# Kernel optimization log

Measured on AMD Instinct MI355X. Metric: run time of the kernel, lower is better.

The kernel has to match this reference:

```python
"""Hybrid bidirectional encoder layer (DEPTH layers, parallel head groups).

Per layer (sandwich RMSNorm around every sub-layer, macaron FFN pair):
  h = x + 1/2 * Post1(SwiGLU_1(Pre1(x)))
  h = h + Post2(W_out[ Norm_A(NA(.)) | Norm_B(SG(.)) | Norm_M(MemXAttn(.)) ])
  h = h + 1/2 * Post3(SwiGLU_2(Pre3(h)))
  h = FinalNorm(h)
All three token mixers read the same normalised input through ONE combined
input projection whose columns are partitioned among the head groups:
  A: 2-D neighbourhood attention on the (ROWS x GRID_W) token grid, window
     min(8, ROWS) x 16 clamped at borders, learned per-head 2-D relative bias.
  B: chunked gMLP spatial gating, u * (W_s LN(v) + b), chunks of 128 positions,
     full (bidirectional) 128x128 W_s per group.
  M: cross-attention (4 heads) into 256 memory tokens.
Inputs: x (BATCH, SEQ, D_MODEL), mem (BATCH, 256, D_MODEL), per-layer weights
stacked along a leading DEPTH axis. Output: (BATCH, SEQ, D_MODEL).
"""
import jax, jax.numpy as jnp
from jax import lax

D_MODEL = 2048
BATCH = 4
SEQ = 4096
DEPTH = 1

GRID_W = 64
N_MEM = 256
HEAD_DIM = 128
NA_HEADS = 8
NA_WIN_ROWS = 8
NA_WIN_COLS = 16
SG_GROUPS = 4
SG_CHUNK = 128
MEM_HEADS = 4
D_NA = NA_HEADS * HEAD_DIM
D_SG = SG_GROUPS * HEAD_DIM
D_MEM = MEM_HEADS * HEAD_DIM
D_MIX = D_NA + D_SG + D_MEM
D_IN = 3 * D_NA + 2 * D_SG + D_MEM
D_FF = 5632
EPS = 1e-6
NEG_INF = -1e30


def _rmsnorm(x, g):
    xf = x.astype(jnp.float32)
    y = xf * lax.rsqrt(jnp.mean(xf * xf, axis=-1, keepdims=True) + EPS)
    return (y * g.astype(jnp.float32)).astype(x.dtype)


def _layernorm(x, g, b):
    xf = x.astype(jnp.float32)
    mu = jnp.mean(xf, axis=-1, keepdims=True)
    var = jnp.mean(jnp.square(xf - mu), axis=-1, keepdims=True)
    y = (xf - mu) * lax.rsqrt(var + EPS)
    return (y * g.astype(jnp.float32) + b.astype(jnp.float32)).astype(x.dtype)


def _swiglu(x, w_gate_up, w_down):
    gu = x @ w_gate_up
    g, u = jnp.split(gu, 2, axis=-1)
    return (jax.nn.silu(g) * u) @ w_down


def _neighbourhood_attention(q, k, v, rpb):
    B, T, H, Dh = q.shape
    rows = T // GRID_W
    kh = min(NA_WIN_ROWS, rows)
    qg = q.reshape(B, rows, GRID_W, H, Dh)
    kg = k.reshape(B, rows, GRID_W, H, Dh)
    vg = v.reshape(B, rows, GRID_W, H, Dh)
    r = jnp.arange(rows)
    row_start = jnp.clip(r - kh // 2, 0, rows - kh)
    key_rows = row_start[:, None] + jnp.arange(kh)[None, :]
    k_blk = kg[:, key_rows]
    v_blk = vg[:, key_rows]
    c = jnp.arange(GRID_W)
    col_start = jnp.clip(c - NA_WIN_COLS // 2, 0, GRID_W - NA_WIN_COLS)
    col_in = (c[None, :] >= col_start[:, None]) & (c[None, :] < col_start[:, None] + NA_WIN_COLS)
    dr = key_rows - r[:, None]
    dc = jnp.clip(c[None, :] - c[:, None], -(NA_WIN_COLS - 1), NA_WIN_COLS - 1)
    bias = rpb[:, dr[:, None, :, None] + (NA_WIN_ROWS - 1),
               dc[None, :, None, :] + (NA_WIN_COLS - 1)]
    scale = Dh ** -0.5
    s = jnp.einsum('brqhd,brikhd->bhrqik', qg, k_blk).astype(jnp.float32) * scale
    s = s + bias[None].astype(jnp.float32)
    s = jnp.where(col_in[None, None, None, :, None, :], s, NEG_INF)
    p = jax.nn.softmax(s.reshape(B, H, rows, GRID_W, kh * GRID_W), axis=-1)
    p = p.reshape(B, H, rows, GRID_W, kh, GRID_W).astype(v.dtype)
    o = jnp.einsum('bhrqik,brikhd->brqhd', p, v_blk)
    return o.reshape(B, T, H * Dh)


def _spatial_gating(z, ln_g, ln_b, w_s, b_s):
    B, T, _ = z.shape
    n = T // SG_CHUNK
    u, vv = jnp.split(z, 2, axis=-1)
    vv = vv.reshape(B, n, SG_CHUNK, SG_GROUPS, HEAD_DIM)
    vv = _layernorm(vv, ln_g, ln_b)
    mixed = jnp.einsum('gpq,bnqgc->bnpgc', w_s, vv) + b_s.T[None, None, :, :, None]
    return u * mixed.reshape(B, T, D_SG)


def _memory_attention(q, mem_n, w_mem_kv):
    B, M, _ = mem_n.shape
    kv = mem_n @ w_mem_kv
    km, vm = jnp.split(kv, 2, axis=-1)
    km = km.reshape(B, M, MEM_HEADS, HEAD_DIM)
    vm = vm.reshape(B, M, MEM_HEADS, HEAD_DIM)
    s = jnp.einsum('bthd,bmhd->bhtm', q, km).astype(jnp.float32) * (HEAD_DIM ** -0.5)
    p = jax.nn.softmax(s, axis=-1).astype(vm.dtype)
    o = jnp.einsum('bhtm,bmhd->bthd', p, vm)
    return o.reshape(q.shape[0], q.shape[1], D_MEM)


def _mixer(xn, mem_n, w_in, w_mem_kv, na_rpb, sg_ln_gain, sg_ln_bias, sg_w_spatial,
           sg_b_spatial, out_norm_na, out_norm_sg, out_norm_mem, w_out):
    B, T, _ = xn.shape
    proj = xn @ w_in
    q_na, k_na, v_na, z_sg, q_mem = jnp.split(
        proj, [D_NA, 2 * D_NA, 3 * D_NA, 3 * D_NA + 2 * D_SG], axis=-1)
    shp = (B, T, NA_HEADS, HEAD_DIM)
    y_na = _neighbourhood_attention(q_na.reshape(shp), k_na.reshape(shp), v_na.reshape(shp), na_rpb)
    y_sg = _spatial_gating(jax.nn.gelu(z_sg), sg_ln_gain, sg_ln_bias, sg_w_spatial, sg_b_spatial)
    y_mem = _memory_attention(q_mem.reshape(B, T, MEM_HEADS, HEAD_DIM), mem_n, w_mem_kv)
    y = jnp.concatenate([_rmsnorm(y_na, out_norm_na),
                         _rmsnorm(y_sg, out_norm_sg),
                         _rmsnorm(y_mem, out_norm_mem)], axis=-1)
    return y @ w_out


def setup_inputs(seed: int = 0) -> dict:
    key = jax.random.key(seed)
    ks = jax.random.split(key, 32)
    L = DEPTH

    def nrm(k, shape, scale):
        return jax.random.normal(k, shape, jnp.float32) * scale

    def gain(k, shape):
        return 1.0 + 0.05 * jax.random.normal(k, shape, jnp.float32)

    return {
        "x": nrm(ks[0], (BATCH, SEQ, D_MODEL), 1.0),
        "mem": nrm(ks[1], (BATCH, N_MEM, D_MODEL), 1.0),
        "ffn1_norm_pre": gain(ks[2], (L, D_MODEL)),
        "ffn1_w_gate_up": nrm(ks[3], (L, D_MODEL, 2 * D_FF), D_MODEL ** -0.5),
        "ffn1_w_down": nrm(ks[4], (L, D_FF, D_MODEL), D_FF ** -0.5),
        "ffn1_norm_post": gain(ks[5], (L, D_MODEL)),
        "mix_norm_pre": gain(ks[6], (L, D_MODEL)),
        "mem_norm": gain(ks[7], (L, D_MODEL)),
        "w_in": nrm(ks[8], (L, D_MODEL, D_IN), D_MODEL ** -0.5),
        "w_mem_kv": nrm(ks[9], (L, D_MODEL, 2 * D_MEM), D_MODEL ** -0.5),
        "na_rpb": nrm(ks[10], (L, NA_HEADS, 2 * NA_WIN_ROWS - 1, 2 * NA_WIN_COLS - 1), 0.1),
        "sg_ln_gain": gain(ks[11], (L, SG_GROUPS, HEAD_DIM)),
        "sg_ln_bias": nrm(ks[12], (L, SG_GROUPS, HEAD_DIM), 0.02),
        "sg_w_spatial": nrm(ks[13], (L, SG_GROUPS, SG_CHUNK, SG_CHUNK), SG_CHUNK ** -0.5),
        "sg_b_spatial": nrm(ks[14], (L, SG_GROUPS, SG_CHUNK), 0.02),
        "out_norm_na": gain(ks[15], (L, D_NA)),
        "out_norm_sg": gain(ks[16], (L, D_SG)),
        "out_norm_mem": gain(ks[17], (L, D_MEM)),
        "w_out": nrm(ks[18], (L, D_MIX, D_MODEL), D_MIX ** -0.5),
        "mix_norm_post": gain(ks[19], (L, D_MODEL)),
        "ffn2_norm_pre": gain(ks[20], (L, D_MODEL)),
        "ffn2_w_gate_up": nrm(ks[21], (L, D_MODEL, 2 * D_FF), D_MODEL ** -0.5),
        "ffn2_w_down": nrm(ks[22], (L, D_FF, D_MODEL), D_FF ** -0.5),
        "ffn2_norm_post": gain(ks[23], (L, D_MODEL)),
        "final_norm": gain(ks[24], (L, D_MODEL)),
    }


def reference(x, mem, ffn1_norm_pre, ffn1_w_gate_up, ffn1_w_down, ffn1_norm_post,
              mix_norm_pre, mem_norm, w_in, w_mem_kv, na_rpb, sg_ln_gain, sg_ln_bias,
              sg_w_spatial, sg_b_spatial, out_norm_na, out_norm_sg, out_norm_mem, w_out,
              mix_norm_post, ffn2_norm_pre, ffn2_w_gate_up, ffn2_w_down, ffn2_norm_post,
              final_norm):
    h = x
    for l in range(DEPTH):
        f = _swiglu(_rmsnorm(h, ffn1_norm_pre[l]), ffn1_w_gate_up[l], ffn1_w_down[l])
        h = h + 0.5 * _rmsnorm(f, ffn1_norm_post[l])
        xn = _rmsnorm(h, mix_norm_pre[l])
        mem_n = _rmsnorm(mem, mem_norm[l])
        m = _mixer(xn, mem_n, w_in[l], w_mem_kv[l], na_rpb[l], sg_ln_gain[l], sg_ln_bias[l],
                   sg_w_spatial[l], sg_b_spatial[l], out_norm_na[l], out_norm_sg[l],
                   out_norm_mem[l], w_out[l])
        h = h + _rmsnorm(m, mix_norm_post[l])
        f = _swiglu(_rmsnorm(h, ffn2_norm_pre[l]), ffn2_w_gate_up[l], ffn2_w_down[l])
        h = h + 0.5 * _rmsnorm(f, ffn2_norm_post[l])
        h = _rmsnorm(h, final_norm[l])
    return h
```

## Files before the change

kernel.hip:

```cpp
#include <hip/hip_runtime.h>
#include <hip/hip_cooperative_groups.h>
#include <cstdio>
namespace cg = cooperative_groups;

#ifndef MULTI_LAUNCH
#define MULTI_LAUNCH 0
#endif
#ifndef NAIVE_GEMM
#define NAIVE_GEMM 0
#endif
#ifndef NAIVE_P5
#define NAIVE_P5 0
#endif

#ifndef PROBE_PH
#define PROBE_PH (-1)
#define PROBE_N 0
#endif

#ifndef P5_REP_PRE
#define P5_REP_PRE 1
#define P5_REP_NA 1
#define P5_REP_MEM 1
#define P5_REP_SG 1
// ... 12 lines not shown
constexpr float QSCALE = 0.08838834764831845f * LOG2E;
constexpr int NPHASE = 12;
constexpr int LDS_BYTES = 156 * 1024;

constexpr size_t WS_WGU1 = 0;
constexpr size_t WS_WD1 = WS_WGU1 + (size_t)NGU * DM * 2;
constexpr size_t WS_WIN = WS_WD1 + (size_t)DM * DFF * 2;
constexpr size_t WS_WMKV = WS_WIN + (size_t)4608 * DM * 2;
constexpr size_t WS_WOUT = WS_WMKV + (size_t)1024 * DM * 2;
constexpr size_t WS_WGU2 = WS_WOUT + (size_t)DM * DM * 2;
constexpr size_t WS_WD2 = WS_WGU2 + (size_t)NGU * DM * 2;
constexpr size_t WS_WSB = WS_WD2 + (size_t)DM * DFF * 2;
constexpr size_t WS_MEMN = WS_WSB + (size_t)4 * 128 * 128 * 2;
constexpr size_t WS_KM = WS_MEMN + (size_t)1024 * DM * 2;
constexpr size_t WS_VMT = WS_KM + (size_t)1024 * 512 * 2;
constexpr size_t WS_XN = WS_VMT + (size_t)512 * 1024 * 2;
constexpr size_t WS_H = WS_XN + (size_t)MTOK * DM * 2;
constexpr size_t WS_PROJ = WS_H;
constexpr size_t WS_VT = WS_H + (size_t)MTOK * PROJ_LD * 2;
constexpr size_t WS_F = WS_H + (size_t)MTOK * DFF * 2;
constexpr size_t WS_END = WS_F + (size_t)MTOK * DM * 2;
static_assert(WS_VT + (size_t)1536 * VT_LD * 2 <= WS_F, "overlay");
constexpr size_t WS_BAR = WS_END;
constexpr size_t WS_TOTAL = WS_BAR + 16384;
static_assert(WS_TOTAL <= (size_t)536870912, "workspace");

__device__ __forceinline__ unsigned pk2(float lo, float hi) { unsigned r; asm("v_cvt_pk_bf16_f32 %0, %1, %2" : "=v"(r) : "v"(lo), "v"(hi)); return r; }
__device__ __forceinline__ float bflo(unsigned u) { return __uint_as_float(u << 16); }
__device__ __forceinline__ float bfhi(unsigned u) { return __uint_as_float(u & 0xffff0000u); }
__device__ __forceinline__ float bf1(bf16_t b) { return __uint_as_float(((unsigned)b) << 16); }
__device__ __forceinline__ float wave_sum(float v) {
#pragma unroll
    for (int o = 1; o < 64; o <<= 1) v += __shfl_xor(v, o);
    return v;
}
__device__ __forceinline__ float fexp2(float x) { return __builtin_amdgcn_exp2f(x); }
__device__ __forceinline__ float frcp(float x) { return __builtin_amdgcn_rcpf(x); }
__device__ __forceinline__ float gelu_tanh(float x) {
    const float t = x * (1.0f + 0.044715f * x * x);
    return x * frcp(1.0f + fexp2(t * (-2.0f * 0.7978845608028654f * LOG2E)));
}
__device__ __forceinline__ float silu_mul(float g, float u) { return g * frcp(1.0f + fexp2(g * (-LOG2E))) * u; }
__device__ __forceinline__ f32x4 mfma16(bf16x8 a, bf16x8 b, f32x4 c) { return __builtin_amdgcn_mfma_f32_16x16x32_bf16(a, b, c, 0, 0, 0); }

struct OutBf {
    bf16_t* base; int ld; int act; float sc;
    __device__ __forceinline__ f32x4 xf(f32x4 v) const {
// ... 8 lines not shown
    __device__ __forceinline__ void st8(int row, int col, f32x4 a, f32x4 b) const {
        a = xf(a); b = xf(b); u32x4 w; w.x = pk2(a.x, a.y); w.y = pk2(a.z, a.w); w.z = pk2(b.x, b.y); w.w = pk2(b.z, b.w);
        *(u32x4*)(base + (size_t)row * ld + col) = w;
    }
};
__device__ __forceinline__ OutBf p4_sel(int job, int pm, int pn, bf16_t* proj, bf16_t* vt, bf16_t* km, bf16_t* vmt) {
    OutBf o; o.act = 0; o.sc = 1.0f; o.base = proj; o.ld = PROJ_LD;
    if (job == 0) { if (pn < 4 || pn >= 10) o.sc = QSCALE; else if (pn >= 8) o.act = 1; }
    if (job == 1) { o.base = vt; o.ld = VT_LD; if (pm >= 4) o.act = 1; }
    if (job == 2) { o.base = km; o.ld = 512; }
    if (job == 3) { o.base = vmt; o.ld = 1024; }
    return o;
}

namespace pg8 {
constexpr int BM = 256, BK = 64, HALF = 128, HTB = HALF * BK * 2, STAGE_BYTES = 8 * HTB, NXCD = 8, WGM = 8;
__device__ __forceinline__ int lds_byte(int r, int c) { const int st = (r >> 4) * 2 + (c >> 5), rr = r & 15, cc = c & 31, ob = rr * 64 + cc * 2; return st * 1024 + (ob ^ (((ob >> 9) & 1) << 5)); }
__device__ __forceinline__ void stage_rc(int b, int& R, int& C) { const int st = b / 1024, sb = b % 1024, swz = sb ^ (((sb >> 9) & 1) << 5); R = (st >> 1) * 16 + swz / 64; C = (st & 1) * 32 + (swz % 64) / 2; }
__device__ __forceinline__ int perm32(int rho) { const int n = rho >> 4, i = rho & 15; return 8 * (i >> 2) + 4 * n + (i & 3); }

struct Unit { int pm, pn, job; const bf16_t* A; const bf16_t* B; };
struct GP {
    int K, G, c, mode, ld, nM0, nN0, total;
    bf16_t* out; const bf16_t *A0, *B0, *A1, *B1, *A2, *B2, *A3, *B3; bf16_t *proj, *vt, *km, *vmt;
};
__device__ __forceinline__ bool sched_next(int i, Unit& u, int G, int c, int total, int mode, int nM0, int nN0, const bf16_t* A0, const bf16_t* B0,
                                           const bf16_t* A1, const bf16_t* B1, const bf16_t* A2, const bf16_t* B2, const bf16_t* A3, const bf16_t* B3) {
    const int L = i * G + c; if (L >= total) return false;
    int job = 0, st = 0, nM = nM0, nN = nN0; const bf16_t* pa = A0; const bf16_t* pb = B0;
    if (mode == 2) {
        if (L >= 768) { job = 1; st = 768; nM = 6; nN = 64; pa = A1; pb = B1; }
        if (L >= 1152) { job = 2; st = 1152; nM = 4; nN = 2; pa = A2; pb = B2; }
        if (L >= 1160) { job = 3; st = 1160; nM = 2; nN = 4; pa = A3; pb = B3; }
    }
    int wgid = L - st; const int nwg = nM * nN;
    { const int q = nwg / NXCD, r = nwg % NXCD, xcd = wgid % NXCD, off = wgid / NXCD; wgid = (xcd < r ? xcd * (q + 1) : r * (q + 1) + (xcd - r) * q) + off; }
    const int nig = WGM * nN, gid = wgid / nig, fm = gid * WGM, gsz = (nM - fm) < WGM ? (nM - fm) : WGM;
    u.pm = fm + ((wgid % nig) % gsz); u.pn = (wgid % nig) / gsz; u.job = job; u.A = pa; u.B = pb; return true;
}
__device__ __forceinline__ void epilogue(const f32x4 (&acc)[2][2][4][2], const Unit& u, int wr, int wc, int fr, int fq, int mode, bf16_t* out, int ld, bf16_t* proj, bf16_t* vt, bf16_t* km, bf16_t* vmt) {
    const int row0 = u.pm * BM + wr * 64 + fr, cb = wc * 32 + 8 * fq;
    if (mode == 0) {
#pragma unroll
        for (int ai = 0; ai < 2; ++ai)
#pragma unroll
            for (int m = 0; m < 4; ++m) {
                const f32x4 g0 = acc[ai][0][m][0], g1 = acc[ai][0][m][1], u0 = acc[ai][1][m][0], u1 = acc[ai][1][m][1];
                u32x4 w;
                w.x = pk2(silu_mul(g0.x, u0.x), silu_mul(g0.y, u0.y)); w.y = pk2(silu_mul(g0.z, u0.z), silu_mul(g0.w, u0.w));
                w.z = pk2(silu_mul(g1.x, u1.x), silu_mul(g1.y, u1.y)); w.w = pk2(silu_mul(g1.z, u1.z), silu_mul(g1.w, u1.w));
                *(u32x4*)(out + (size_t)(row0 + ai * HALF + m * 16) * DFF + u.pn * 128 + cb) = w;
            }
    } else {
        OutBf o; o.base = out; o.ld = ld; o.act = 0; o.sc = 1.0f;
        if (mode == 2) o = p4_sel(u.job, u.pm, u.pn, proj, vt, km, vmt);
#pragma unroll
        for (int ai = 0; ai < 2; ++ai)
#pragma unroll
            for (int m = 0; m < 4; ++m)
#pragma unroll
                for (int bj = 0; bj < 2; ++bj)
                    o.st8(row0 + ai * HALF + m * 16, u.pn * BM + bj * HALF + cb, acc[ai][bj][m][0], acc[ai][bj][m][1]);
    }
}

__device__ __forceinline__ void gemm_phase(LAS unsigned char* lds, const GP p, const int tid) {
    const int K = p.K; const size_t tstep = (size_t)256 * K * 2;
#define SNEXT(i, u) sched_next(i, u, p.G, p.c, p.total, p.mode, p.nM0, p.nN0, p.A0, p.B0, p.A1, p.B1, p.A2, p.B2, p.A3, p.B3)
#define APTR(u) ((const char*)(u).A + (size_t)(u).pm * tstep)
#define BPTR(u) ((const char*)(u).B + (size_t)(u).pn * tstep)
    const int wid = __builtin_amdgcn_readfirstlane(tid >> 6), lane = tid & 63, wr = wid >> 2, wc = wid & 3, fr = lane & 15, fq = lane >> 4;
    const int nt = K / BK;
    unsigned voffA[2], voffB[2];
#pragma unroll
    for (int i = 0; i < 2; ++i) { int R, C; stage_rc(tid * 16 + i * 8192, R, C); const int Rb = (R & ~31) + perm32(R & 31);
        voffA[i] = (unsigned)(R * K + C) * 2u; voffB[i] = (unsigned)(Rb * K + C) * 2u; }
    const size_t kstep = (size_t)(BK * 2);
    const size_t hstep = (size_t)HALF * K * 2;
    const unsigned ldsw = (unsigned)wid * 1024u;
    const int aoff = lds_byte(wr * 64 + fr, fq * 8), boff = lds_byte(wc * 32 + fr, fq * 8);
#define PG8_SA(b, h) (((b) * 2 + (h)) * HTB)
#define PG8_SB(b, h) ((4 + (b) * 2 + (h)) * HTB)
#define PG8_STAGE(bufoff, gbase, voff) do { _Pragma("unroll") for (int _i = 0; _i < 2; ++_i) \
        __builtin_amdgcn_global_load_lds((const unsigned*)((const char*)(gbase) + (voff)[_i]), (LAS unsigned*)(lds + (bufoff) + ldsw + _i * 8192), 16, 0, 0); } while (0)
#define PG8_LDA(dst, b, h) do { _Pragma("unroll") for (int m = 0; m < 4; ++m) _Pragma("unroll") for (int k = 0; k < 2; ++k) dst[m][k] = *(const LAS bf16x8*)(lds + PG8_SA(b, h) + aoff + m * 2048 + k * 1024); } while (0)
// ... 20 lines not shown
    PG8_STAGE(PG8_SB(0, 0), cB, voffB); PG8_STAGE(PG8_SB(0, 1), cB + hstep, voffB); PG8_STAGE(PG8_SA(0, 0), cA, voffA); PG8_STAGE(PG8_SA(0, 1), cA + hstep, voffA);
    if (wr == 1) PG8_BAR;
    PG8_WAIT_V(2); PG8_BAR;
    PG8_STAGE(PG8_SB(1, 0), cB + kstep, voffB); PG8_STAGE(PG8_SA(1, 0), cA + kstep, voffA); PG8_STAGE(PG8_SB(1, 1), cB + hstep + kstep, voffB);
    PG8_WAIT_V(6); PG8_BAR;
    for (;;) {
        const bool has_next = SNEXT(ui + 1, nxt);
        const char* nA = has_next ? APTR(nxt) : cA; const char* nB = has_next ? BPTR(nxt) : cB;
        for (int t = 0; t < nt; t += 2) {
            const bool last = (t == nt - 2);
            const char* a1 = cA + (size_t)(t + 1) * kstep;
            const char* a2 = last ? nA : cA + (size_t)(t + 2) * kstep; const char* b2 = last ? nB : cB + (size_t)(t + 2) * kstep;
            const char* a3 = a2 + kstep; const char* b3 = b2 + kstep;
            PG8_LDB(B0, 0, 0); PG8_LDB(B1, 0, 1); PG8_SCHED; PG8_LDA(At, 0, 0); PG8_STAGE(PG8_SA(1, 1), a1 + hstep, voffA);
            PG8_WAIT_V(8); PG8_WAIT_L(0); PG8_BAR; PG8_MMA(0, 0, At, B0); PG8_MMA(0, 1, At, B1); PG8_BAR; PG8_SCHED;
            PG8_LDA(At, 0, 1); PG8_STAGE(PG8_SB(0, 0), b2, voffB); PG8_STAGE(PG8_SB(0, 1), b2 + hstep, voffB); PG8_STAGE(PG8_SA(0, 0), a2, voffA);
            PG8_WAIT_V(8); PG8_WAIT_L(0); PG8_BAR; PG8_MMA(1, 0, At, B0); PG8_MMA(1, 1, At, B1); PG8_BAR; PG8_SCHED;
            PG8_LDB(B0, 1, 0); PG8_LDB(B1, 1, 1); PG8_SCHED; PG8_LDA(At, 1, 0); PG8_STAGE(PG8_SA(0, 1), a2 + hstep, voffA);
            PG8_WAIT_V(8); PG8_WAIT_L(0); PG8_BAR; PG8_MMA(0, 0, At, B0); PG8_MMA(0, 1, At, B1); PG8_BAR; PG8_SCHED;
            PG8_LDA(At, 1, 1); PG8_STAGE(PG8_SB(1, 0), b3, voffB); PG8_STAGE(PG8_SB(1, 1), b3 + hstep, voffB); PG8_STAGE(PG8_SA(1, 0), a3, voffA);
            PG8_WAIT_V(8); PG8_WAIT_L(0); PG8_BAR; PG8_MMA(1, 0, At, B0); PG8_MMA(1, 1, At, B1); PG8_BAR; PG8_SCHED;
        }
        if (wr == 0) PG8_BAR;
        epilogue(acc, cur, wr, wc, fr, fq, p.mode, p.out, p.ld, p.proj, p.vt, p.km, p.vmt);
        if (!has_next) break;
#pragma unroll
        for (int a = 0; a < 2; ++a)
#pragma unroll
            for (int b = 0; b < 2; ++b)
#pragma unroll
                for (int m = 0; m < 4; ++m)
#pragma unroll
                    for (int n = 0; n < 2; ++n) acc[a][b][m][n] = (f32x4){0.f, 0.f, 0.f, 0.f};
        cur = nxt; cA = nA; cB = nB; ++ui;
        if (wr == 1) PG8_BAR;
    }
    PG8_WAIT_V(0);
    PG8_BAR;
#undef SNEXT
#undef APTR
#undef BPTR
#undef PG8_SA
#undef PG8_SB
#undef PG8_STAGE
#undef PG8_LDA
#undef PG8_LDB
#undef PG8_MMA
// ... 41 lines not shown
            for (int j = 0; j < 2; ++j) { g[i][j] = (f32x4){0.f, 0.f, 0.f, 0.f}; u[i][j] = (f32x4){0.f, 0.f, 0.f, 0.f}; }
        const bf16_t* ap = A + (size_t)(row0 + fr) * K + fq * 8; const bf16_t* bp = Wt + (size_t)(wrow + fr) * K + fq * 8;
        for (int k = 0; k < K; k += 32) {
            bf16x8 a[4], bg[2], bu[2];
#pragma unroll
            for (int i = 0; i < 4; ++i) a[i] = *(const bf16x8*)(ap + (size_t)i * 16 * K + k);
#pragma unroll
            for (int j = 0; j < 2; ++j) { bg[j] = *(const bf16x8*)(bp + (size_t)j * 16 * K + k); bu[j] = *(const bf16x8*)(bp + (size_t)(128 + j * 16) * K + k); }
#pragma unroll
            for (int i = 0; i < 4; ++i)
#pragma unroll
                for (int j = 0; j < 2; ++j) { g[i][j] = mfma16(bg[j], a[i], g[i][j]); u[i][j] = mfma16(bu[j], a[i], u[i][j]); }
        }
#pragma unroll
        for (int i = 0; i < 4; ++i)
#pragma unroll
            for (int j = 0; j < 2; ++j) {
                u32x2 w; w.x = pk2(silu_mul(g[i][j].x, u[i][j].x), silu_mul(g[i][j].y, u[i][j].y)); w.y = pk2(silu_mul(g[i][j].z, u[i][j].z), silu_mul(g[i][j].w, u[i][j].w));
                *(u32x2*)(H + (size_t)(row0 + i * 16 + fr) * DFF + h0 + j * 16 + fq * 4) = w;
            }
    }
}

__device__ __forceinline__ void transpose_item(const float* W, int K, int N, bf16_t* WT, int kb, int nbd, int src0, LAS float* scr, int lane) {
    const int k0 = kb * 64;
    const float* wp = W + (size_t)(k0 + (lane >> 4)) * N + src0 + (lane & 15) * 4;
    f32x4 v[16];
#pragma unroll
    for (int i = 0; i < 16; ++i) v[i] = *(const f32x4*)(wp + (size_t)(4 * i) * N);
#pragma unroll
    for (int i = 0; i < 16; ++i) { LAS float* s = scr + (4 * i + (lane >> 4)) * 65 + (lane & 15) * 4; s[0] = v[i].x; s[1] = v[i].y; s[2] = v[i].z; s[3] = v[i].w; }
    const int c = lane & 7;
#pragma unroll
    for (int jj = 0; jj < 8; ++jj) {
        const int n = (lane >> 3) + 8 * jj; const LAS float* s = scr + (8 * c) * 65 + n;
        u32x4 o; o.x = pk2(s[0], s[65]); o.y = pk2(s[2 * 65], s[3 * 65]); o.z = pk2(s[4 * 65], s[5 * 65]); o.w = pk2(s[6 * 65], s[7 * 65]);
        *(u32x4*)(WT + (size_t)(nbd * 64 + n) * K + k0 + 8 * c) = o;
    }
}
__device__ __forceinline__ int map_gu(int nb) { const int j = nb >> 2, part = nb & 3; return part < 2 ? 128 * j + 64 * part : DFF + 128 * j + 64 * (part - 2); }
__device__ __forceinline__ int map_win(int nb) { const int n = nb * 64; return n < 2048 ? n : n < 2560 ? n + 1024 : n < 3072 ? n + 1536 : n < 4096 ? n - 1024 : n - 512; }

__device__ __forceinline__ void norm_row_bf16(const float* xr, const float* g, bf16_t* o, int lane) {
    f32x4 v[8]; float s = 0.f;
#pragma unroll
    for (int j = 0; j < 8; ++j) { v[j] = *(const f32x4*)(xr + 256 * j + 4 * lane); s += (v[j].x * v[j].x + v[j].y * v[j].y) + (v[j].z * v[j].z + v[j].w * v[j].w); }
    const float rs = rsqrtf(wave_sum(s) * (1.0f / DM) + EPS);
#pragma unroll
    for (int j = 0; j < 8; ++j) { const f32x4 gv = *(const f32x4*)(g + 256 * j + 4 * lane);
        u32x2 w; w.x = pk2(v[j].x * rs * gv.x, v[j].y * rs * gv.y); w.y = pk2(v[j].z * rs * gv.z, v[j].w * rs * gv.w);
        *(u32x2*)(o + 256 * j + 4 * lane) = w; }
}
template <bool FINAL, bool HIN_F32>
__device__ __forceinline__ void resid_row(const bf16_t* f, const void* hin, bf16_t* hout, const float* gpost, float alpha, const float* gnext, bf16_t* xn, float* fin, int lane) {
    f32x4 v[8]; float s = 0.f;
#pragma unroll
    for (int j = 0; j < 8; ++j) { const u32x2 w = *(const u32x2*)(f + 256 * j + 4 * lane); v[j] = (f32x4){bflo(w.x), bfhi(w.x), bflo(w.y), bfhi(w.y)};
        s += (v[j].x * v[j].x + v[j].y * v[j].y) + (v[j].z * v[j].z + v[j].w * v[j].w); }
    f32x4 hv[8];
#pragma unroll
    for (int j = 0; j < 8; ++j) {
        if (HIN_F32) hv[j] = *(const f32x4*)((const float*)hin + 256 * j + 4 * lane);
        else { const u32x2 w = *(const u32x2*)((const bf16_t*)hin + 256 * j + 4 * lane); hv[j] = (f32x4){bflo(w.x), bfhi(w.x), bflo(w.y), bfhi(w.y)}; } }
    const float rs = rsqrtf(wave_sum(s) * (1.0f / DM) + EPS) * alpha;
    float s2 = 0.f;
#pragma unroll
    for (int j = 0; j < 8; ++j) { const f32x4 gv = *(const f32x4*)(gpost + 256 * j + 4 * lane);
        v[j] = hv[j] + v[j] * rs * gv; s2 += (v[j].x * v[j].x + v[j].y * v[j].y) + (v[j].z * v[j].z + v[j].w * v[j].w); }
    const float rs2 = rsqrtf(wave_sum(s2) * (1.0f / DM) + EPS);
#pragma unroll
    for (int j = 0; j < 8; ++j) { const f32x4 gv = *(const f32x4*)(gnext + 256 * j + 4 * lane); const f32x4 o = v[j] * rs2 * gv;
        if (FINAL) *(f32x4*)(fin + 256 * j + 4 * lane) = o;
        else { u32x2 w; w.x = pk2(o.x, o.y); w.y = pk2(o.z, o.w); *(u32x2*)(xn + 256 * j + 4 * lane) = w;
               u32x2 hw; hw.x = pk2(v[j].x, v[j].y); hw.y = pk2(v[j].z, v[j].w); *(u32x2*)(hout + 256 * j + 4 * lane) = hw; } }
}
__device__ __forceinline__ void rescale_row(bf16_t* y, const float* gna, const float* gsg, const float* gmem, int lane) {
    u32x4 w[4]; float ss[4];
#pragma unroll
    for (int j = 0; j < 4; ++j) { w[j] = *(const u32x4*)(y + 512 * j + 8 * lane);
        const float a0 = bflo(w[j].x), a1 = bfhi(w[j].x), a2 = bflo(w[j].y), a3 = bfhi(w[j].y), a4 = bflo(w[j].z), a5 = bfhi(w[j].z), a6 = bflo(w[j].w), a7 = bfhi(w[j].w);
        ss[j] = (a0 * a0 + a1 * a1) + (a2 * a2 + a3 * a3) + (a4 * a4 + a5 * a5) + (a6 * a6 + a7 * a7); }
    const float rna = rsqrtf(wave_sum(ss[0] + ss[1]) * (1.0f / 1024) + EPS), rsg = rsqrtf(wave_sum(ss[2]) * (1.0f / 512) + EPS), rme = rsqrtf(wave_sum(ss[3]) * (1.0f / 512) + EPS);
#pragma unroll
    for (int j = 0; j < 4; ++j) {
        const float* g = (j < 2 ? gna + 512 * j : j == 2 ? gsg : gmem) + 8 * lane; const float r = j < 2 ? rna : j == 2 ? rsg : rme;
        const f32x4 g0 = *(const f32x4*)g, g1 = *(const f32x4*)(g + 4);
        u32x4 o; o.x = pk2(bflo(w[j].x) * r * g0.x, bfhi(w[j].x) * r * g0.y); o.y = pk2(bflo(w[j].y) * r * g0.z, bfhi(w[j].y) * r * g0.w);
        o.z = pk2(bflo(w[j].z) * r * g1.x, bfhi(w[j].z) * r * g1.y); o.w = pk2(bflo(w[j].w) * r * g1.z, bfhi(w[j].w) * r * g1.w);
        *(u32x4*)(y + 512 * j + 8 * lane) = o; }
}

struct Ptrs {
    const float* in[25]; float* out; unsigned char* ws;
};
constexpr int VVT_LD = 136, KSTR = 272, KT_BYTES = 69632, VSTR_NA = 144, VSTR_MEM = 272, RPB_OFF = 143360;
static_assert(KT_BYTES + 512 * VSTR_NA <= RPB_OFF && KT_BYTES + 256 * VSTR_MEM <= RPB_OFF && 512 * VVT_LD * 2 <= RPB_OFF && RPB_OFF + 8 * 465 * 4 <= LDS_BYTES, "P5 LDS map");

// ... 31 lines not shown
    const bf16x8 pb = __builtin_bit_cast(bf16x8, pw);
#pragma unroll
    for (int d = 0; d < 8; ++d) {
        u32x4 vw; vw.x = vlo[d].x; vw.y = vlo[d].y; vw.z = vhi[d].x; vw.w = vhi[d].y;
        o[d] = mfma16(__builtin_bit_cast(bf16x8, vw), pb, o[d] * alpha);
    }
}
__device__ __forceinline__ void attn_init(f32x4 (&o)[8], float& m, float& l) {
#pragma unroll
    for (int d = 0; d < 8; ++d) o[d] = (f32x4){0.f, 0.f, 0.f, 0.f};
    m = -3.0e38f; l = 0.f;
}
__device__ __forceinline__ void attn_finish(const f32x4 (&o)[8], float l, bf16_t* yp) {
    l += __shfl_xor(l, 16); l += __shfl_xor(l, 32);
    const float inv = frcp(l);
#pragma unroll
    for (int d = 0; d < 8; ++d) { u32x2 w; w.x = pk2(o[d].x * inv, o[d].y * inv); w.y = pk2(o[d].z * inv, o[d].w * inv); *(u32x2*)(yp + d * 16) = w; }
}
#define P5_LAUNDER() int tid = tid_in; asm volatile("" : "+v"(tid)); const int lane = tid & 63, fr = lane & 15, fq = lane >> 4
__device__ __forceinline__ void p5_unit(const Ptrs& P, LAS unsigned char* lds, int unit, int tid_in, int wave) {
    const bf16_t* proj = (const bf16_t*)(P.ws + WS_PROJ); const bf16_t* vt = (const bf16_t*)(P.ws + WS_VT);
    const bf16_t* km = (const bf16_t*)(P.ws + WS_KM); const bf16_t* vmt = (const bf16_t*)(P.ws + WS_VMT);
    const bf16_t* wsb = (const bf16_t*)(P.ws + WS_WSB);
    bf16_t* Y = (bf16_t*)(P.ws + WS_XN);
    const int b = unit >> 6, r = unit & 63, tok0 = b * SEQ + r * 64;
    const int rs = min(max(r - 4, 0), 56);
    LAS float* rpb = (LAS float*)(lds + RPB_OFF);
    LAS bf16_t* vvt = (LAS bf16_t*)lds;
    __syncthreads();
    for (int i = tid_in; i < 8 * 15 * 31; i += 512) rpb[i] = P.in[10][i] * LOG2E;
    for (int rep = 0; rep < P5_REP_PRE; ++rep) {
        P5_LAUNDER(); (void)fr; (void)fq;
        const int g = wave & 3, q = (wave >> 2) * 64 + lane, ctok = b * SEQ + (r >> 1) * 128;
        const bf16_t* vs = vt + (size_t)(1024 + g * 128) * VT_LD + ctok + q;
        float s = 0.f, ss = 0.f;
        LAS bf16_t* vq = vvt + (g * 128) * VVT_LD + q;
#pragma unroll 32
        for (int c = 0; c < 128; ++c) { const bf16_t xb = vs[(size_t)c * VT_LD]; const float x = bf1(xb); s += x; ss += x * x; vq[c * VVT_LD] = xb; }
        const float mu = s * (1.0f / 128), var = fmaxf(ss * (1.0f / 128) - mu * mu, 0.f), rstd = rsqrtf(var + EPS);
        const float* lg = P.in[11] + g * 128; const float* lb = P.in[12] + g * 128;
#pragma unroll 16
        for (int c = 0; c < 128; ++c) { const float x = bf1(vq[c * VVT_LD]); const float yv = (x - mu) * rstd * lg[c] + lb[c];
            vq[c * VVT_LD] = (bf16_t)(pk2(yv, 0.f) & 0xffffu); }
    }
    __syncthreads();
    for (int rep = 0; rep < P5_REP_SG; ++rep) {
        P5_LAUNDER();
// ... 210 lines not shown
            asm volatile("s_waitcnt vmcnt(0)" ::: "memory");
        } else {
            XB_SPIN(xb_ld(&bar[XB_XGEN(b.x)]) == gen, bar);
            __builtin_amdgcn_fence(__ATOMIC_ACQUIRE, "agent");
            asm volatile("s_waitcnt vmcnt(0)" ::: "memory");
        }
    }
    __syncthreads();
}

struct Args { const float* in[25]; float* out; unsigned char* ws; int ph_lo, ph_hi; };

__global__ void __launch_bounds__(512, 2) fwd_kernel(Args a) {
    extern __shared__ __attribute__((aligned(16))) unsigned char smem[];
    LAS unsigned char* lds = (LAS unsigned char*)smem;
    cg::grid_group grid = cg::this_grid();
    const int wave0 = __builtin_amdgcn_readfirstlane((int)threadIdx.x >> 6);
    const int G = gridDim.x, bid = blockIdx.x, ngw = G * 8;
    Ptrs P;
#pragma unroll
    for (int i = 0; i < 25; ++i) P.in[i] = a.in[i];
    P.out = a.out; P.ws = a.ws;
    unsigned char* ws = a.ws;
    bf16_t* XN = (bf16_t*)(ws + WS_XN); bf16_t* H = (bf16_t*)(ws + WS_H); bf16_t* F = (bf16_t*)(ws + WS_F);

    int probe_rep = 0;
    const bool multi = (a.ph_hi - a.ph_lo) > 1;
    volatile LAS unsigned* xb_st = (volatile LAS unsigned*)(lds + LDS_BYTES - 16);
    XcdBarrier bar; bar.bar = (unsigned*)(ws + WS_BAR); bar.x = 0; bar.st = xb_st;
    if (multi) { if (threadIdx.x == 0) { xb_st[0] = 0u; xb_st[1] = 0u; } __syncthreads(); bar = xcd_barrier_post((unsigned*)(ws + WS_BAR), xb_st); }
    if (a.ph_hi > 1000) grid.sync();
    if (PROBE_PH == 99) for (int i = 0; i < PROBE_N; ++i) xcd_barrier(bar);
    for (int ph = a.ph_lo; ph < a.ph_hi; ++ph) {
        if (ph == 6 && !NAIVE_P5) continue;
        int tid = wave0 * 64 + (int)__builtin_amdgcn_mbcnt_hi(~0u, __builtin_amdgcn_mbcnt_lo(~0u, 0u)); asm volatile("" : "+v"(tid));
        const int lane = tid & 63, wave = __builtin_amdgcn_readfirstlane(tid >> 6), gw = bid * 8 + wave;
        const bool is_gemm = (ph == 1 || ph == 2 || ph == 4 || ph == 7 || ph == 9 || ph == 10);
        if (is_gemm) {
            pg8::GP p; p.K = DM; p.G = G; p.c = bid; p.mode = 1; p.ld = DM; p.out = F; p.nM0 = 64; p.nN0 = 8; p.total = 512;
            p.proj = (bf16_t*)(ws + WS_PROJ); p.vt = (bf16_t*)(ws + WS_VT); p.km = (bf16_t*)(ws + WS_KM); p.vmt = (bf16_t*)(ws + WS_VMT);
            const bf16_t* win = (const bf16_t*)(ws + WS_WIN); const bf16_t* wmkv = (const bf16_t*)(ws + WS_WMKV); const bf16_t* memn = (const bf16_t*)(ws + WS_MEMN);
            p.A0 = XN; p.B0 = (const bf16_t*)(ws + WS_WOUT);
            p.A1 = win + (size_t)3072 * DM; p.B1 = XN; p.A2 = memn; p.B2 = wmkv; p.A3 = wmkv + (size_t)512 * DM; p.B3 = memn;
            if (ph == 1 || ph == 9) { p.B0 = (const bf16_t*)(ws + (ph == 1 ? WS_WGU1 : WS_WGU2)); p.nN0 = 44; p.total = 64 * 44; p.mode = 0; p.out = H; }
            else if (ph == 2 || ph == 10) { p.A0 = H; p.B0 = (const bf16_t*)(ws + (ph == 2 ? WS_WD1 : WS_WD2)); p.K = DFF; }
            else if (ph == 4) { p.B0 = win; p.nN0 = 12; p.total = 1168; p.mode = 2; }
#if NAIVE_GEMM
            if (p.mode == 0) simple_gemm_swiglu(p.A0, p.B0, H, gw, ngw, lane);
            else {
                simple_gemm_job(p.A0, p.B0, p.nM0 * 256, p.nN0 * 256, p.K, 0, p.proj, p.vt, p.km, p.vmt, p.mode, p.out, p.ld, gw, ngw, lane);
                if (p.mode == 2) {
                    simple_gemm_job(p.A1, p.B1, 6 * 256, 64 * 256, p.K, 1, p.proj, p.vt, p.km, p.vmt, 2, p.out, p.ld, gw, ngw, lane);
                    simple_gemm_job(p.A2, p.B2, 4 * 256, 2 * 256, p.K, 2, p.proj, p.vt, p.km, p.vmt, 2, p.out, p.ld, gw, ngw, lane);
                    simple_gemm_job(p.A3, p.B3, 2 * 256, 4 * 256, p.K, 3, p.proj, p.vt, p.km, p.vmt, 2, p.out, p.ld, gw, ngw, lane);
                }
            }
#else
            pg8::gemm_phase(lds, p, tid);
#endif
        } else if (ph == 0) {
            LAS float* scr = (LAS float*)(lds + wave * (64 * 65 * 4));
            constexpr int I_GU = 32 * 176, I_D = 88 * 32, I_IN = 32 * 72, I_MKV = 32 * 16, I_OUT = 32 * 32;
            constexpr int NITEMS = 2 * I_GU + 2 * I_D + I_IN + I_MKV + I_OUT;
            for (int it = gw; it < NITEMS; it += ngw) {
                int r = it;
                if (r < I_GU) { const int nb = r % 176; transpose_item(P.in[3], DM, NGU, (bf16_t*)(ws + WS_WGU1), r / 176, nb, map_gu(nb), scr, lane); continue; } r -= I_GU;
                if (r < I_GU) { const int nb = r % 176; transpose_item(P.in[21], DM, NGU, (bf16_t*)(ws + WS_WGU2), r / 176, nb, map_gu(nb), scr, lane); continue; } r -= I_GU;
                if (r < I_D) { const int nb = r % 32; transpose_item(P.in[4], DFF, DM, (bf16_t*)(ws + WS_WD1), r / 32, nb, nb * 64, scr, lane); continue; } r -= I_D;
                if (r < I_D) { const int nb = r % 32; transpose_item(P.in[22], DFF, DM, (bf16_t*)(ws + WS_WD2), r / 32, nb, nb * 64, scr, lane); continue; } r -= I_D;
                if (r < I_IN) { const int nb = r % 72; transpose_item(P.in[8], DM, 4608, (bf16_t*)(ws + WS_WIN), r / 72, nb, map_win(nb), scr, lane); continue; } r -= I_IN;
                if (r < I_MKV) { const int nb = r % 16; transpose_item(P.in[9], DM, 1024, (bf16_t*)(ws + WS_WMKV), r / 16, nb, nb * 64, scr, lane); continue; } r -= I_MKV;
                { const int nb = r % 32; transpose_item(P.in[18], DM, DM, (bf16_t*)(ws + WS_WOUT), r / 32, nb, nb * 64, scr, lane); }
            }
            for (int i = gw * 64 + lane; i < 4 * 128 * 128 / 2; i += ngw * 64) { const float2 v = *(const float2*)(P.in[13] + 2 * i); ((unsigned*)(ws + WS_WSB))[i] = pk2(v.x, v.y); }
            for (int m = gw; m < MTOK; m += ngw) norm_row_bf16(P.in[0] + (size_t)m * DM, P.in[2], XN + (size_t)m * DM, lane);
            for (int m = gw; m < 1024; m += ngw) norm_row_bf16(P.in[1] + (size_t)m * DM, P.in[7], (bf16_t*)(ws + WS_MEMN) + (size_t)m * DM, lane);
        } else if (ph == 3) {
            for (int m = gw; m < MTOK; m += ngw) resid_row<false, true>(F + (size_t)m * DM, P.in[0] + (size_t)m * DM, (bf16_t*)(P.out + (size_t)m * DM), P.in[5], 0.5f, P.in[6], XN + (size_t)m * DM, nullptr, lane);
        } else if (ph == 8) {
            for (int m = gw; m < MTOK; m += ngw) resid_row<false, false>(F + (size_t)m * DM, P.out + (size_t)m * DM, (bf16_t*)(P.out + (size_t)m * DM), P.in[19], 1.0f, P.in[20], XN + (size_t)m * DM, nullptr, lane);
        } else if (ph == 11) {
            for (int m = gw; m < MTOK; m += ngw) resid_row<true, false>(F + (size_t)m * DM, P.out + (size_t)m * DM, nullptr, P.in[23], 0.5f, P.in[24], nullptr, P.out + (size_t)m * DM, lane);
        } else if (ph == 5) {
#if NAIVE_P5
            naive_p5(P, gw, ngw, lane);
#else
            for (int u = bid; u < 256; u += G) p5_unit(P, lds, u, tid, wave);
#endif
        } else if (ph == 6) {
            for (int m = gw; m < MTOK; m += ngw) rescale_row(XN + (size_t)m * DM, P.in[15], P.in[16], P.in[17], lane);
        }
        if (ph + 1 < a.ph_hi) xcd_barrier(bar);
        if (ph == PROBE_PH && probe_rep < PROBE_N) { ++probe_rep; --ph; }
    }
}

extern "C" void kernel_launch(void* const* d_in, const int* in_sizes, int n_in, void* d_out, int out_size, void* d_ws, size_t ws_size, hipStream_t stream) {
    static int grid = 0;
    if (grid == 0) {
        if (n_in != 25 || out_size != MTOK * DM || ws_size < WS_TOTAL) { fprintf(stderr, "kernel_launch: unexpected problem (n_in %d, out %d, ws %zu < %zu)\n", n_in, out_size, ws_size, (size_t)WS_TOTAL); grid = -1; return; }
        int dev = 0, cus = 0, per_cu = 0;
        (void)hipGetDevice(&dev);
        (void)hipDeviceGetAttribute(&cus, hipDeviceAttributeMultiprocessorCount, dev);
        (void)hipFuncSetAttribute((const void*)fwd_kernel, hipFuncAttributeMaxDynamicSharedMemorySize, LDS_BYTES);
        (void)hipOccupancyMaxActiveBlocksPerMultiprocessor(&per_cu, (const void*)fwd_kernel, 512, LDS_BYTES);
// ... 23 lines not shown
```

Measured before the change: 2.693 ms.

## Fold RMSNorm gains into weights and apply row scales in GEMM epilogues

The pre-norm gains for the FFN and mixer input projections are folded into the transposed weights. The per-row rsqrt scales are stored in a small float buffer and applied in the GEMM epilogues instead of writing a separately normalised activation. The residual stream is kept in bf16 in the XN buffer, and the mixer output Y is redirected to the output buffer. This removes a full normalised-activation write and read per sub-layer and lets the residual phases write one tensor instead of two. In exchange the epilogues do extra scaling work and the buffer aliasing becomes more intricate.

```diff
diff --git a/kernel.hip b/kernel.hip
--- a/kernel.hip
+++ b/kernel.hip
@@ -58,7 +58,8 @@
 constexpr size_t WS_END = WS_F + (size_t)MTOK * DM * 2;
 static_assert(WS_VT + (size_t)1536 * VT_LD * 2 <= WS_F, "overlay");
 constexpr size_t WS_BAR = WS_END;
-constexpr size_t WS_TOTAL = WS_BAR + 16384;
+constexpr size_t WS_RS = WS_BAR + 16384;
+constexpr size_t WS_TOTAL = WS_RS + (size_t)MTOK * 4;
 static_assert(WS_TOTAL <= (size_t)536870912, "workspace");
 
 __device__ __forceinline__ unsigned pk2(float lo, float hi) { unsigned r; asm("v_cvt_pk_bf16_f32 %0, %1, %2" : "=v"(r) : "v"(lo), "v"(hi)); return r; }
@@ -113,7 +114,7 @@
 struct Unit { int pm, pn, job; const bf16_t* A; const bf16_t* B; };
 struct GP {
     int K, G, c, mode, ld, nM0, nN0, total;
-    bf16_t* out; const bf16_t *A0, *B0, *A1, *B1, *A2, *B2, *A3, *B3; bf16_t *proj, *vt, *km, *vmt;
+    bf16_t* out; const bf16_t *A0, *B0, *A1, *B1, *A2, *B2, *A3, *B3; bf16_t *proj, *vt, *km, *vmt; const float* rs;
 };
 __device__ __forceinline__ bool sched_next(int i, Unit& u, int G, int c, int total, int mode, int nM0, int nN0, const bf16_t* A0, const bf16_t* B0,
                                            const bf16_t* A1, const bf16_t* B1, const bf16_t* A2, const bf16_t* B2, const bf16_t* A3, const bf16_t* B3) {
@@ -129,14 +130,15 @@
     const int nig = WGM * nN, gid = wgid / nig, fm = gid * WGM, gsz = (nM - fm) < WGM ? (nM - fm) : WGM;
     u.pm = fm + ((wgid % nig) % gsz); u.pn = (wgid % nig) / gsz; u.job = job; u.A = pa; u.B = pb; return true;
 }
-__device__ __forceinline__ void epilogue(const f32x4 (&acc)[2][2][4][2], const Unit& u, int wr, int wc, int fr, int fq, int mode, bf16_t* out, int ld, bf16_t* proj, bf16_t* vt, bf16_t* km, bf16_t* vmt) {
+__device__ __forceinline__ void epilogue(const f32x4 (&acc)[2][2][4][2], const Unit& u, int wr, int wc, int fr, int fq, int mode, bf16_t* out, int ld, bf16_t* proj, bf16_t* vt, bf16_t* km, bf16_t* vmt, const float* rs) {
     const int row0 = u.pm * BM + wr * 64 + fr, cb = wc * 32 + 8 * fq;
     if (mode == 0) {
 #pragma unroll
         for (int ai = 0; ai < 2; ++ai)
 #pragma unroll
             for (int m = 0; m < 4; ++m) {
-                const f32x4 g0 = acc[ai][0][m][0], g1 = acc[ai][0][m][1], u0 = acc[ai][1][m][0], u1 = acc[ai][1][m][1];
+                const float r = rs[row0 + ai * HALF + m * 16];
+                const f32x4 g0 = acc[ai][0][m][0] * r, g1 = acc[ai][0][m][1] * r, u0 = acc[ai][1][m][0] * r, u1 = acc[ai][1][m][1] * r;
                 u32x4 w;
                 w.x = pk2(silu_mul(g0.x, u0.x), silu_mul(g0.y, u0.y)); w.y = pk2(silu_mul(g0.z, u0.z), silu_mul(g0.w, u0.w));
                 w.z = pk2(silu_mul(g1.x, u1.x), silu_mul(g1.y, u1.y)); w.w = pk2(silu_mul(g1.z, u1.z), silu_mul(g1.w, u1.w));
@@ -145,13 +147,20 @@
     } else {
         OutBf o; o.base = out; o.ld = ld; o.act = 0; o.sc = 1.0f;
         if (mode == 2) o = p4_sel(u.job, u.pm, u.pn, proj, vt, km, vmt);
+        const bool rowsc = (mode == 2 && u.job == 0), colsc = (mode == 2 && u.job == 1);
+        f32x4 c0[2], c1[2];
+#pragma unroll
+        for (int bj = 0; bj < 2; ++bj) { c0[bj] = (f32x4){1.f, 1.f, 1.f, 1.f}; c1[bj] = c0[bj];
+            if (colsc) { const float* cp = rs + u.pn * BM + bj * HALF + cb; c0[bj] = *(const f32x4*)cp; c1[bj] = *(const f32x4*)(cp + 4); } }
 #pragma unroll
         for (int ai = 0; ai < 2; ++ai)
 #pragma unroll
-            for (int m = 0; m < 4; ++m)
+            for (int m = 0; m < 4; ++m) {
+                const float r = rowsc ? rs[row0 + ai * HALF + m * 16] : 1.0f;
 #pragma unroll
                 for (int bj = 0; bj < 2; ++bj)
-                    o.st8(row0 + ai * HALF + m * 16, u.pn * BM + bj * HALF + cb, acc[ai][bj][m][0], acc[ai][bj][m][1]);
+                    o.st8(row0 + ai * HALF + m * 16, u.pn * BM + bj * HALF + cb, acc[ai][bj][m][0] * c0[bj] * r, acc[ai][bj][m][1] * c1[bj] * r);
+            }
     }
 }
 
@@ -218,7 +227,7 @@
             PG8_WAIT_V(8); PG8_WAIT_L(0); PG8_BAR; PG8_MMA(1, 0, At, B0); PG8_MMA(1, 1, At, B1); PG8_BAR; PG8_SCHED;
         }
         if (wr == 0) PG8_BAR;
-        epilogue(acc, cur, wr, wc, fr, fq, p.mode, p.out, p.ld, p.proj, p.vt, p.km, p.vmt);
+        epilogue(acc, cur, wr, wc, fr, fq, p.mode, p.out, p.ld, p.proj, p.vt, p.km, p.vmt, p.rs);
         if (!has_next) break;
 #pragma unroll
         for (int a = 0; a < 2; ++a)
@@ -306,14 +315,15 @@
     }
 }
 
-__device__ __forceinline__ void transpose_item(const float* W, int K, int N, bf16_t* WT, int kb, int nbd, int src0, LAS float* scr, int lane) {
+__device__ __forceinline__ void transpose_item(const float* W, int K, int N, bf16_t* WT, int kb, int nbd, int src0, LAS float* scr, int lane, const float* gk = nullptr) {
     const int k0 = kb * 64;
     const float* wp = W + (size_t)(k0 + (lane >> 4)) * N + src0 + (lane & 15) * 4;
     f32x4 v[16];
 #pragma unroll
     for (int i = 0; i < 16; ++i) v[i] = *(const f32x4*)(wp + (size_t)(4 * i) * N);
 #pragma unroll
-    for (int i = 0; i < 16; ++i) { LAS float* s = scr + (4 * i + (lane >> 4)) * 65 + (lane & 15) * 4; s[0] = v[i].x; s[1] = v[i].y; s[2] = v[i].z; s[3] = v[i].w; }
+    for (int i = 0; i < 16; ++i) { if (gk) v[i] = v[i] * gk[k0 + 4 * i + (lane >> 4)];
+        LAS float* s = scr + (4 * i + (lane >> 4)) * 65 + (lane & 15) * 4; s[0] = v[i].x; s[1] = v[i].y; s[2] = v[i].z; s[3] = v[i].w; }
     const int c = lane & 7;
 #pragma unroll
     for (int jj = 0; jj < 8; ++jj) {
@@ -335,28 +345,34 @@
         u32x2 w; w.x = pk2(v[j].x * rs * gv.x, v[j].y * rs * gv.y); w.y = pk2(v[j].z * rs * gv.z, v[j].w * rs * gv.w);
         *(u32x2*)(o + 256 * j + 4 * lane) = w; }
 }
-template <bool FINAL, bool HIN_F32>
-__device__ __forceinline__ void resid_row(const bf16_t* f, const void* hin, bf16_t* hout, const float* gpost, float alpha, const float* gnext, bf16_t* xn, float* fin, int lane) {
+__device__ __forceinline__ void x_row(const float* xr, bf16_t* h, float* rs_out, int lane) {
     f32x4 v[8]; float s = 0.f;
+#pragma unroll
+    for (int j = 0; j < 8; ++j) { v[j] = *(const f32x4*)(xr + 256 * j + 4 * lane); s += (v[j].x * v[j].x + v[j].y * v[j].y) + (v[j].z * v[j].z + v[j].w * v[j].w); }
+#pragma unroll
+    for (int j = 0; j < 8; ++j) { u32x2 w; w.x = pk2(v[j].x, v[j].y); w.y = pk2(v[j].z, v[j].w); *(u32x2*)(h + 256 * j + 4 * lane) = w; }
+    const float rs = rsqrtf(wave_sum(s) * (1.0f / DM) + EPS);
+    if (lane == 0) *rs_out = rs;
+}
+template <bool FINAL>
+__device__ __forceinline__ void resid_row(const bf16_t* f, bf16_t* h, const float* gpost, float alpha, float* rs_out, const float* gnext, float* fin, int lane) {
+    f32x4 v[8], hv[8]; float s = 0.f;
 #pragma unroll
     for (int j = 0; j < 8; ++j) { const u32x2 w = *(const u32x2*)(f + 256 * j + 4 * lane); v[j] = (f32x4){bflo(w.x), bfhi(w.x), bflo(w.y), bfhi(w.y)};
         s += (v[j].x * v[j].x + v[j].y * v[j].y) + (v[j].z * v[j].z + v[j].w * v[j].w); }
-    f32x4 hv[8];
-#pragma unroll
-    for (int j = 0; j < 8; ++j) {
-        if (HIN_F32) hv[j] = *(const f32x4*)((const float*)hin + 256 * j + 4 * lane);
-        else { const u32x2 w = *(const u32x2*)((const bf16_t*)hin + 256 * j + 4 * lane); hv[j] = (f32x4){bflo(w.x), bfhi(w.x), bflo(w.y), bfhi(w.y)}; } }
+#pragma unroll
+    for (int j = 0; j < 8; ++j) { const u32x2 w = *(const u32x2*)(h + 256 * j + 4 * lane); hv[j] = (f32x4){bflo(w.x), bfhi(w.x), bflo(w.y), bfhi(w.y)}; }
     const float rs = rsqrtf(wave_sum(s) * (1.0f / DM) + EPS) * alpha;
     float s2 = 0.f;
 #pragma unroll
     for (int j = 0; j < 8; ++j) { const f32x4 gv = *(const f32x4*)(gpost + 256 * j + 4 * lane);
-        v[j] = hv[j] + v[j] * rs * gv; s2 += (v[j].x * v[j].x + v[j].y * v[j].y) + (v[j].z * v[j].z + v[j].w * v[j].w); }
+        v[j] = hv[j] + v[j] * rs * gv; s2 += (v[j].x * v[j].x + v[j].y * v[j].y) + (v[j].z * v[j].z + v[j].w * v[j].w);
+        if (!FINAL) { u32x2 hw; hw.x = pk2(v[j].x, v[j].y); hw.y = pk2(v[j].z, v[j].w); *(u32x2*)(h + 256 * j + 4 * lane) = hw; } }
     const float rs2 = rsqrtf(wave_sum(s2) * (1.0f / DM) + EPS);
-#pragma unroll
-    for (int j = 0; j < 8; ++j) { const f32x4 gv = *(const f32x4*)(gnext + 256 * j + 4 * lane); const f32x4 o = v[j] * rs2 * gv;
-        if (FINAL) *(f32x4*)(fin + 256 * j + 4 * lane) = o;
-        else { u32x2 w; w.x = pk2(o.x, o.y); w.y = pk2(o.z, o.w); *(u32x2*)(xn + 256 * j + 4 * lane) = w;
-               u32x2 hw; hw.x = pk2(v[j].x, v[j].y); hw.y = pk2(v[j].z, v[j].w); *(u32x2*)(hout + 256 * j + 4 * lane) = hw; } }
+    if (!FINAL) { if (lane == 0) *rs_out = rs2; }
+    else {
+#pragma unroll
+        for (int j = 0; j < 8; ++j) { const f32x4 gv = *(const f32x4*)(gnext + 256 * j + 4 * lane); *(f32x4*)(fin + 256 * j + 4 * lane) = v[j] * rs2 * gv; } }
 }
 __device__ __forceinline__ void rescale_row(bf16_t* y, const float* gna, const float* gsg, const float* gmem, int lane) {
     u32x4 w[4]; float ss[4];
@@ -434,7 +450,7 @@
     const bf16_t* proj = (const bf16_t*)(P.ws + WS_PROJ); const bf16_t* vt = (const bf16_t*)(P.ws + WS_VT);
     const bf16_t* km = (const bf16_t*)(P.ws + WS_KM); const bf16_t* vmt = (const bf16_t*)(P.ws + WS_VMT);
     const bf16_t* wsb = (const bf16_t*)(P.ws + WS_WSB);
-    bf16_t* Y = (bf16_t*)(P.ws + WS_XN);
+    bf16_t* Y = (bf16_t*)P.out;
     const int b = unit >> 6, r = unit & 63, tok0 = b * SEQ + r * 64;
     const int rs = min(max(r - 4, 0), 56);
     LAS float* rpb = (LAS float*)(lds + RPB_OFF);
@@ -691,7 +707,8 @@
     for (int i = 0; i < 25; ++i) P.in[i] = a.in[i];
     P.out = a.out; P.ws = a.ws;
     unsigned char* ws = a.ws;
-    bf16_t* XN = (bf16_t*)(ws + WS_XN); bf16_t* H = (bf16_t*)(ws + WS_H); bf16_t* F = (bf16_t*)(ws + WS_F);
+    bf16_t* XN = (bf16_t*)(ws + WS_XN)  ; bf16_t* H = (bf16_t*)(ws + WS_H); bf16_t* F = (bf16_t*)(ws + WS_F);
+    float* RS = (float*)(ws + WS_RS); bf16_t* Yb = (bf16_t*)a.out;
 
     int probe_rep = 0;
     const bool multi = (a.ph_hi - a.ph_lo) > 1;
@@ -709,9 +726,10 @@
             pg8::GP p; p.K = DM; p.G = G; p.c = bid; p.mode = 1; p.ld = DM; p.out = F; p.nM0 = 64; p.nN0 = 8; p.total = 512;
             p.proj = (bf16_t*)(ws + WS_PROJ); p.vt = (bf16_t*)(ws + WS_VT); p.km = (bf16_t*)(ws + WS_KM); p.vmt = (bf16_t*)(ws + WS_VMT);
             const bf16_t* win = (const bf16_t*)(ws + WS_WIN); const bf16_t* wmkv = (const bf16_t*)(ws + WS_WMKV); const bf16_t* memn = (const bf16_t*)(ws + WS_MEMN);
-            p.A0 = XN; p.B0 = (const bf16_t*)(ws + WS_WOUT);
+            p.rs = RS; p.A0 = XN; p.B0 = (const bf16_t*)(ws + WS_WOUT);
             p.A1 = win + (size_t)3072 * DM; p.B1 = XN; p.A2 = memn; p.B2 = wmkv; p.A3 = wmkv + (size_t)512 * DM; p.B3 = memn;
             if (ph == 1 || ph == 9) { p.B0 = (const bf16_t*)(ws + (ph == 1 ? WS_WGU1 : WS_WGU2)); p.nN0 = 44; p.total = 64 * 44; p.mode = 0; p.out = H; }
+            else if (ph == 7) { p.A0 = Yb; }
             else if (ph == 2 || ph == 10) { p.A0 = H; p.B0 = (const bf16_t*)(ws + (ph == 2 ? WS_WD1 : WS_WD2)); p.K = DFF; }
             else if (ph == 4) { p.B0 = win; p.nN0 = 12; p.total = 1168; p.mode = 2; }
 #if NAIVE_GEMM
@@ -733,23 +751,23 @@
             constexpr int NITEMS = 2 * I_GU + 2 * I_D + I_IN + I_MKV + I_OUT;
             for (int it = gw; it < NITEMS; it += ngw) {
                 int r = it;
-                if (r < I_GU) { const int nb = r % 176; transpose_item(P.in[3], DM, NGU, (bf16_t*)(ws + WS_WGU1), r / 176, nb, map_gu(nb), scr, lane); continue; } r -= I_GU;
-                if (r < I_GU) { const int nb = r % 176; transpose_item(P.in[21], DM, NGU, (bf16_t*)(ws + WS_WGU2), r / 176, nb, map_gu(nb), scr, lane); continue; } r -= I_GU;
+                if (r < I_GU) { const int nb = r % 176; transpose_item(P.in[3], DM, NGU, (bf16_t*)(ws + WS_WGU1), r / 176, nb, map_gu(nb), scr, lane, P.in[2]); continue; } r -= I_GU;
+                if (r < I_GU) { const int nb = r % 176; transpose_item(P.in[21], DM, NGU, (bf16_t*)(ws + WS_WGU2), r / 176, nb, map_gu(nb), scr, lane, P.in[20]); continue; } r -= I_GU;
                 if (r < I_D) { const int nb = r % 32; transpose_item(P.in[4], DFF, DM, (bf16_t*)(ws + WS_WD1), r / 32, nb, nb * 64, scr, lane); continue; } r -= I_D;
                 if (r < I_D) { const int nb = r % 32; transpose_item(P.in[22], DFF, DM, (bf16_t*)(ws + WS_WD2), r / 32, nb, nb * 64, scr, lane); continue; } r -= I_D;
-                if (r < I_IN) { const int nb = r % 72; transpose_item(P.in[8], DM, 4608, (bf16_t*)(ws + WS_WIN), r / 72, nb, map_win(nb), scr, lane); continue; } r -= I_IN;
+                if (r < I_IN) { const int nb = r % 72; transpose_item(P.in[8], DM, 4608, (bf16_t*)(ws + WS_WIN), r / 72, nb, map_win(nb), scr, lane, P.in[6]); continue; } r -= I_IN;
                 if (r < I_MKV) { const int nb = r % 16; transpose_item(P.in[9], DM, 1024, (bf16_t*)(ws + WS_WMKV), r / 16, nb, nb * 64, scr, lane); continue; } r -= I_MKV;
                 { const int nb = r % 32; transpose_item(P.in[18], DM, DM, (bf16_t*)(ws + WS_WOUT), r / 32, nb, nb * 64, scr, lane); }
             }
             for (int i = gw * 64 + lane; i < 4 * 128 * 128 / 2; i += ngw * 64) { const float2 v = *(const float2*)(P.in[13] + 2 * i); ((unsigned*)(ws + WS_WSB))[i] = pk2(v.x, v.y); }
-            for (int m = gw; m < MTOK; m += ngw) norm_row_bf16(P.in[0] + (size_t)m * DM, P.in[2], XN + (size_t)m * DM, lane);
+            for (int m = gw; m < MTOK; m += ngw) x_row(P.in[0] + (size_t)m * DM, XN + (size_t)m * DM, RS + m, lane);
             for (int m = gw; m < 1024; m += ngw) norm_row_bf16(P.in[1] + (size_t)m * DM, P.in[7], (bf16_t*)(ws + WS_MEMN) + (size_t)m * DM, lane);
         } else if (ph == 3) {
-            for (int m = gw; m < MTOK; m += ngw) resid_row<false, true>(F + (size_t)m * DM, P.in[0] + (size_t)m * DM, (bf16_t*)(P.out + (size_t)m * DM), P.in[5], 0.5f, P.in[6], XN + (size_t)m * DM, nullptr, lane);
+            for (int m = gw; m < MTOK; m += ngw) resid_row<false>(F + (size_t)m * DM, XN + (size_t)m * DM, P.in[5], 0.5f, RS + m, nullptr, nullptr, lane);
         } else if (ph == 8) {
-            for (int m = gw; m < MTOK; m += ngw) resid_row<false, false>(F + (size_t)m * DM, P.out + (size_t)m * DM, (bf16_t*)(P.out + (size_t)m * DM), P.in[19], 1.0f, P.in[20], XN + (size_t)m * DM, nullptr, lane);
+            for (int m = gw; m < MTOK; m += ngw) resid_row<false>(F + (size_t)m * DM, XN + (size_t)m * DM, P.in[19], 1.0f, RS + m, nullptr, nullptr, lane);
         } else if (ph == 11) {
-            for (int m = gw; m < MTOK; m += ngw) resid_row<true, false>(F + (size_t)m * DM, P.out + (size_t)m * DM, nullptr, P.in[23], 0.5f, P.in[24], nullptr, P.out + (size_t)m * DM, lane);
+            for (int m = gw; m < MTOK; m += ngw) resid_row<true>(F + (size_t)m * DM, XN + (size_t)m * DM, P.in[23], 0.5f, nullptr, P.in[24], P.out + (size_t)m * DM, lane);
         } else if (ph == 5) {
 #if NAIVE_P5
             naive_p5(P, gw, ngw, lane);
```

Result: faster. 2.623 ms (-2.6%).
